# Kernel tuning notes

Hardware: AMD Instinct MI355X
Metric: run time of the kernel (lower is better)

The kernel has to match this reference:

```python
import math
import jax, jax.numpy as jnp
from jax import lax

D_MODEL = 1024
BATCH = 8
SEQ = 2048
DEPTH = 2
DEC_BATCH = 128
DEC_SEQ = 8
PAST_LEN = 2048
PAGE_SIZE = 128

N_EVEN = (DEPTH + 1) // 2
N_ODD = DEPTH // 2
EPS = 1e-6
ROPE_THETA = 10000.0
Q_BLOCK = 128
NEG_INF = -1e30
FORCE = 1e4

RET_HEADS = 4
RET_DK = 64
RET_DV = 128
RET_CHUNK = 128
A_WIDTH = RET_HEADS * RET_DV

NSA_HEADS = 8
NSA_KV_HEADS = 2
NSA_DH = 64
NSA_HPG = NSA_HEADS // NSA_KV_HEADS
B_WIDTH = NSA_HEADS * NSA_DH
L_CMP = 32
CMP_STRIDE = 16
CMP_RATIO = L_CMP // CMP_STRIDE
L_SEL = 64
N_SEL = 8
WINDOW = 512
N_FULL_KV = 4
N_WIN_KV = 2

S5_WIDTH = D_MODEL
S5_GROUP = 16
S5_GROUPS = S5_WIDTH // S5_GROUP
S5_STATE = 64

EVEN_SPLITS = (RET_HEADS * RET_DK, RET_HEADS * RET_DK, A_WIDTH, A_WIDTH, B_WIDTH, 6 * NSA_KV_HEADS * NSA_DH, 3 * NSA_HEADS, B_WIDTH)
EVEN_IN = 2 * RET_HEADS * RET_DK + 2 * A_WIDTH + 2 * B_WIDTH + 6 * NSA_KV_HEADS * NSA_DH + 3 * NSA_HEADS
MIX_EVEN = A_WIDTH + B_WIDTH


def _rmsnorm(x, g):
    xf = x.astype(jnp.float32)
    y = xf * lax.rsqrt(jnp.mean(xf * xf, axis=-1, keepdims=True) + EPS)
    return (y * g.astype(jnp.float32)).astype(x.dtype)


def _rope(x, pos):
    half = x.shape[-1] // 2
    inv = ROPE_THETA ** (-jnp.arange(half, dtype=jnp.float32) / half)
    ang = pos.astype(jnp.float32)[:, None] * inv[None, :]
    cos = jnp.cos(ang)[:, None, :]
    sin = jnp.sin(ang)[:, None, :]
    xf = x.astype(jnp.float32)
    x1, x2 = xf[..., :half], xf[..., half:]
    return jnp.concatenate([x1 * cos - x2 * sin, x2 * cos + x1 * sin], axis=-1).astype(x.dtype)


def _split(x, sizes):
    outs, o = [], 0
    for s in sizes:
        outs.append(x[..., o:o + s])
        o += s
    return outs


def _head_groupnorm(o, g):
    mu = jnp.mean(o, axis=-1, keepdims=True)
    var = jnp.mean(jnp.square(o - mu), axis=-1, keepdims=True)
    y = (o - mu) * lax.rsqrt(var + EPS)
    B, L, H, dv = o.shape
    return y.reshape(B, L, H * dv) * g.astype(jnp.float32)


def _retention(q, k, v, s0):
    f32 = jnp.float32
    q, k, v, s0 = q.astype(f32), k.astype(f32), v.astype(f32), s0.astype(f32)
    B, L, H, dk = q.shape
    dv = v.shape[-1]
    C = min(RET_CHUNK, L)
    n = L // C
    log_g = jnp.log(1.0 - 2.0 ** (-5.0 - jnp.arange(H, dtype=f32)))
    idx = jnp.arange(C, dtype=f32)
    diff = idx[:, None] - idx[None, :]
    causal = diff >= 0
    decay_mat = jnp.exp(jnp.where(causal, diff, 0.0)[None] * log_g[:, None, None]) * causal[None]
    q_decay = jnp.exp((idx + 1.0)[None, :] * log_g[:, None]).T[None, :, :, None]
    k_decay = jnp.exp((C - 1.0 - idx)[None, :] * log_g[:, None]).T[None, :, :, None]
    chunk_decay = jnp.exp(C * log_g)[None, :, None, None]

    def step(S, xs):
        qc, kc, vc = xs
        scores = jnp.einsum('bihd,bjhd->bhij', qc, kc) * decay_mat[None]
        intra = jnp.einsum('bhij,bjhe->bihe', scores, vc)
        cross = jnp.einsum('bihd,bhde->bihe', qc * q_decay, S)
        S_new = S * chunk_decay + jnp.einsum('bjhd,bjhe->bhde', kc * k_decay, vc)
        return S_new, intra + cross

    to_chunks = lambda a: a.reshape(B, n, C, H, a.shape[-1]).transpose(1, 0, 2, 3, 4)
    S_fin, o = lax.scan(step, s0, (to_chunks(q), to_chunks(k), to_chunks(v)))
    o = o.transpose(1, 0, 2, 3, 4).reshape(B, L, H, dv)
    return o, S_fin


def _nsa(q, kv_full, kv_win, gates, cmp_pos, cmp_w):
    f32 = jnp.float32
    B, Tq, H, dh = q.shape
    Tk = kv_full.shape[1]
    Tw = kv_win.shape[1]
    G = NSA_KV_HEADS
    q_pos0 = Tk - Tq
    kw_start = Tk - Tw
    scale = dh ** -0.5

    nh = Tk // CMP_STRIDE
    n_c = nh - CMP_RATIO + 1
    halves = kv_full[:, :nh * CMP_STRIDE, :2].reshape(B, nh, CMP_STRIDE, 2, G, dh)
    comp = None
    for r in range(CMP_RATIO):
        w_r = cmp_w[:, r * CMP_STRIDE:(r + 1) * CMP_STRIDE]
        p_r = cmp_pos[:, r * CMP_STRIDE:(r + 1) * CMP_STRIDE]
        part = jnp.einsum('bnlcgd,clde->bncge', halves, w_r) + jnp.einsum('cld,clde->ce', p_r, w_r)[None, None, :, None, :]
        part = part[:, r:r + n_c]
        comp = part if comp is None else comp + part
    ck, cv = comp[:, :, 0], comp[:, :, 1]
    cmp_end = jnp.arange(n_c, dtype=jnp.int32) * CMP_STRIDE + (L_CMP - 1)

    n_s = -(-Tk // L_SEL)
    tk_pad = n_s * L_SEL
    sel_kv = jnp.pad(kv_full[:, :, 2:4], ((0, 0), (0, tk_pad - Tk), (0, 0), (0, 0), (0, 0)))
    sel_kv = sel_kv.reshape(B, n_s, L_SEL, 2, G, dh).transpose(0, 4, 1, 2, 3, 5)
    ks_blk, vs_blk = sel_kv[..., 0, :], sel_kv[..., 1, :]
    c_start = jnp.arange(n_c, dtype=jnp.int32) * CMP_STRIDE
    s_start = jnp.arange(n_s, dtype=jnp.int32) * L_SEL
    overlap = ((c_start[:, None] < s_start[None, :] + L_SEL) & (s_start[None, :] < c_start[:, None] + L_CMP)).astype(f32)
    n_top = min(N_SEL, n_s)
    blk_ids = jnp.arange(n_s, dtype=jnp.int32)
    bi = jnp.arange(B)[:, None, None, None]
    gi = jnp.arange(G)[None, :, None, None]

    kwp = jnp.pad(kv_win, ((0, 0), (WINDOW, 0), (0, 0), (0, 0), (0, 0)))

    qb = min(Q_BLOCK, Tq)
    nqb = Tq // qb
    qg = q.reshape(B, nqb, qb, G, NSA_HPG, dh).transpose(1, 0, 2, 3, 4, 5)
    gg = gates.reshape(B, nqb, qb, G, NSA_HPG, 3).transpose(1, 0, 2, 3, 4, 5)
    starts = q_pos0 + jnp.arange(nqb, dtype=jnp.int32) * qb

    def block(args):
        qblk, gblk, p0 = args
        tpos = p0 + jnp.arange(qb, dtype=jnp.int32)
        s1 = jnp.einsum('bqghd,bngd->bqghn', qblk, ck).astype(f32) * scale
        vmask = (cmp_end[None, :] <= tpos[:, None])[None, :, None, None, :]
        p1 = jax.nn.softmax(jnp.where(vmask, s1, NEG_INF), axis=-1) * vmask
        o_cmp = jnp.einsum('bqghn,bngd->bqghd', p1.astype(cv.dtype), cv)
        imp = jnp.einsum('bqghn,ns->bqgs', p1, overlap)
        cur = tpos // L_SEL
        forced = (blk_ids[None, :] == 0) | (blk_ids[None, :] == cur[:, None]) | (blk_ids[None, :] == cur[:, None] - 1)
        valid_s = s_start[None, :] <= tpos[:, None]
        score = jnp.where(forced[None, :, None, :], FORCE, imp)
        score = jnp.where(valid_s[None, :, None, :], score, -FORCE)
        _, sel = lax.top_k(score, n_top)
        sel = sel.transpose(0, 2, 1, 3)
        kg = ks_blk[bi, gi, sel].reshape(B, G, qb, n_top * L_SEL, dh)
        vg = vs_blk[bi, gi, sel].reshape(B, G, qb, n_top * L_SEL, dh)
        kpos = (sel[..., None] * L_SEL + jnp.arange(L_SEL, dtype=jnp.int32)).reshape(B, G, qb, n_top * L_SEL)
        m2 = (kpos <= tpos[None, None, :, None]).transpose(0, 2, 1, 3)[:, :, :, None, :]
        s2 = jnp.einsum('bqghd,bgqkd->bqghk', qblk, kg).astype(f32) * scale
        p2 = jax.nn.softmax(jnp.where(m2, s2, NEG_INF), axis=-1)
        o_sel = jnp.einsum('bqghk,bgqkd->bqghd', p2.astype(vg.dtype), vg)
        kwb = lax.dynamic_slice_in_dim(kwp, p0 - kw_start, WINDOW + qb, axis=1)
        kpos_w = p0 - WINDOW + jnp.arange(WINDOW + qb, dtype=jnp.int32)
        m3 = (kpos_w[None, :] <= tpos[:, None]) & (kpos_w[None, :] > tpos[:, None] - WINDOW) & (kpos_w[None, :] >= 0)
        s3 = jnp.einsum('bqghd,bkgd->bqghk', qblk, kwb[:, :, 0]).astype(f32) * scale
        p3 = jax.nn.softmax(jnp.where(m3[None, :, None, None, :], s3, NEG_INF), axis=-1)
        o_win = jnp.einsum('bqghk,bkgd->bqghd', p3.astype(kwb.dtype), kwb[:, :, 1])
        o = gblk[..., 0:1] * o_cmp + gblk[..., 1:2] * o_sel + gblk[..., 2:3] * o_win
        return o.astype(qblk.dtype)

    out = lax.map(block, (qg, gg, starts))
    return out.transpose(1, 0, 2, 3, 4, 5).reshape(B, Tq, H * dh)


def _even_layer(x, pos0, s_ret, kv_past, win_past, norm_g, w_in, w_out, gn_gain, q_norm, k_norm, cmp_pos, cmp_w):
    B, L, _ = x.shape
    pos = pos0 + jnp.arange(L, dtype=jnp.int32)
    h = _rmsnorm(x, norm_g)
    proj = jnp.einsum('bld,de->ble', h, w_in)
    qa, ka, va, za, qn, kvb, gl, zb = _split(proj, EVEN_SPLITS)
    qa = _rope(qa.reshape(B, L, RET_HEADS, RET_DK), pos)
    ka = _rope(ka.reshape(B, L, RET_HEADS, RET_DK), pos) * (RET_DK ** -0.5)
    va = va.reshape(B, L, RET_HEADS, RET_DV)
    oa, s_ret_new = _retention(qa, ka, va, s_ret)
    oa = _head_groupnorm(oa, gn_gain).astype(x.dtype) * jax.nn.silu(za)
    qn = _rope(_rmsnorm(qn.reshape(B, L, NSA_HEADS, NSA_DH), q_norm), pos)
    kvb = kvb.reshape(B, L, 6, NSA_KV_HEADS, NSA_DH)
    k_c = _rope(_rmsnorm(kvb[:, :, 0], k_norm[0]), pos)
    k_s = _rope(_rmsnorm(kvb[:, :, 2], k_norm[1]), pos)
    k_w = _rope(_rmsnorm(kvb[:, :, 4], k_norm[2]), pos)
    full_new = jnp.stack([k_c, kvb[:, :, 1], k_s, kvb[:, :, 3]], axis=2)
    win_new = jnp.stack([k_w, kvb[:, :, 5]], axis=2)
    kv_full = full_new if kv_past is None else jnp.concatenate([kv_past.astype(full_new.dtype), full_new], axis=1)
    kv_win = win_new if win_past is None else jnp.concatenate([win_past.astype(win_new.dtype), win_new], axis=1)
    gates = jax.nn.sigmoid(gl.reshape(B, L, NSA_HEADS, 3))
    ob = _nsa(qn, kv_full, kv_win, gates, cmp_pos, cmp_w) * jax.nn.silu(zb)
    y = x + jnp.einsum('ble,ed->bld', jnp.concatenate([oa, ob], axis=-1), w_out)
    keep = min(WINDOW, kv_win.shape[1])
    return y, s_ret_new, full_new, kv_win[:, kv_win.shape[1] - keep:]


def _complex_affine_combine(e1, e2):
    a1r, a1i, b1r, b1i = e1
    a2r, a2i, b2r, b2i = e2
# ... rest of the reference not shown
```

## Files before the change

### kernel.hip

```cpp
#include <hip/hip_runtime.h>
#include <cstdio>
#include <cstdint>
#include <cmath>
#ifndef MK_N_LAUNCHES
#define MK_N_LAUNCHES 1
#endif
namespace pg8 {
#define PG8_LAS __attribute__((address_space(3)))
typedef unsigned short bf16_t;
typedef short bf16x8 __attribute__((ext_vector_type(8)));
typedef float f32x4 __attribute__((ext_vector_type(4)));
typedef unsigned u32x4 __attribute__((ext_vector_type(4)));
constexpr int BM = 256, BK = 64, HALF = 128, HTB = HALF * BK * 2  , STAGE_BYTES = 8 * HTB, NXCD = 8, WGM = 8;

__host__ __device__ __forceinline__ int lds_byte(int r, int c) { const int st = (r >> 4) * 2 + (c >> 5), rr = r & 15, cc = c & 31, ob = rr * 64 + cc * 2; return st * 1024 + (ob ^ (((ob >> 9) & 1) << 5)); }
__host__ __device__ __forceinline__ void stage_rc(int b, int& R, int& C) { const int st = b / 1024, sb = b % 1024, swz = sb ^ (((sb >> 9) & 1) << 5); R = (st >> 1) * 16 + swz / 64; C = (st & 1) * 32 + (swz % 64) / 2; }
__host__ __device__ __forceinline__ int perm32(int rho) { const int n = rho >> 4, i = rho & 15; return 8 * (i >> 2) + 4 * n + (i & 3); }

struct Unit { int pm, pn; };
struct Gemm { const bf16_t* A; const bf16_t* Bt; int M, N, K; };

struct StaticOrder {
    int nM, nN, nwg, G, c;
    __host__ __device__ void init(int M, int N, int G_, int c_) { nM = M / BM; nN = N / BM; nwg = nM * nN; G = G_; c = c_; }
// ... 650 lines not shown
        if (j < 8) { const float* base = cwin + ((size_t)b * 512 + 64 * j) * 256 + g * 64; at::wave_tile_f32(base, base + 128, 256, KP, VP, lane); }
        else at::wave_tile_new8(KXS + (size_t)4 * 131072 + (size_t)b * 1024 + g * 512, KXS + (size_t)5 * 131072 + (size_t)b * 1024 + g * 512, KP, VP, lane);
        f32x16 p0, p1; at::qkt(p0, p1, KP, qr, r32, hi);
        at::mask_tile(p0, p1, j == 0 ? ql : -1, j == 8 ? ql : 63, hi);
        at::st_update(sw, p0, p1, VP + voff, wsf, r32, hi);
    }
    if (hi == 0) { MM[(0 * 8 + wid) * 32 + r32] = ss.m; MM[(1 * 8 + wid) * 32 + r32] = sw.m; }
    __syncthreads();
    {
        float Ms = -INFINITY, Mw = -INFINITY;
#pragma unroll
        for (int w = 0; w < 8; ++w) { Ms = fmaxf(Ms, MM[(0 * 8 + w) * 32 + r32]); Mw = fmaxf(Mw, MM[(1 * 8 + w) * 32 + r32]); }
        const float fs = __builtin_amdgcn_exp2f(ss.m - Ms), fw = __builtin_amdgcn_exp2f(sw.m - Mw);
        if (hi == 0) { LL[(0 * 8 + wid) * 32 + r32] = ss.l * fs; LL[(1 * 8 + wid) * 32 + r32] = sw.l * fw; }
        LAS float* OPs = (LAS float*)(L + (0 * 8 + wid) * 8192); LAS float* OPw = (LAS float*)(L + (1 * 8 + wid) * 8192);
        if (hi == 0) wsf[r32] = fs;
#pragma unroll
        for (int r = 0; r < 16; ++r) { const int orow = at::crow(r, hi); const float a = wsf[orow]; OPs[orow * 64 + r32] = ss.o[0][r] * a; OPs[orow * 64 + 32 + r32] = ss.o[1][r] * a; }
        if (hi == 0) wsf[32 + r32] = fw;
#pragma unroll
        for (int r = 0; r < 16; ++r) { const int orow = at::crow(r, hi); const float a = wsf[32 + orow]; OPw[orow * 64 + r32] = sw.o[0][r] * a; OPw[orow * 64 + 32 + r32] = sw.o[1][r] * a; }
    }
    __syncthreads();
    {
        const int row = tid >> 4, dq = (tid & 15) * 4;
        f32x4 os = {0.f, 0.f, 0.f, 0.f}, ow = {0.f, 0.f, 0.f, 0.f}; float ls = 0.f, lw = 0.f;
#pragma unroll
        for (int w = 0; w < 8; ++w) { os = os + *(LAS const f32x4*)(L + (0 * 8 + w) * 8192 + (row * 64 + dq) * 4); ow = ow + *(LAS const f32x4*)(L + (1 * 8 + w) * 8192 + (row * 64 + dq) * 4);
            ls += LL[(0 * 8 + w) * 32 + row]; lw += LL[(1 * 8 + w) * 32 + row]; }
        const f32x4 oc = *(LAS const f32x4*)(OC + row * 64 + dq);
        const float w0 = GW[row], w1 = GW[32 + row] / ls, w2 = GW[64 + row] / lw;
        const size_t tok = (size_t)TP + b * 8 + (row >> 2); const int hd = 4 * g + (row & 3);
        const bf16* ZB = WSP(const bf16, WS_ZB); bf16* MIX = WSP(bf16, WS_MIX);
        const u32x2 zr = *(const u32x2*)(ZB + tok * 512 + hd * 64 + dq);
        const float z0 = __uint_as_float(zr.x << 16), z1 = __uint_as_float(zr.x & 0xffff0000u), z2 = __uint_as_float(zr.y << 16), z3 = __uint_as_float(zr.y & 0xffff0000u);
        const float v0 = (w0 * oc[0] + w1 * os[0] + w2 * ow[0]) * siluf_(z0), v1 = (w0 * oc[1] + w1 * os[1] + w2 * ow[1]) * siluf_(z1);
        const float v2 = (w0 * oc[2] + w1 * os[2] + w2 * ow[2]) * siluf_(z2), v3 = (w0 * oc[3] + w1 * os[3] + w2 * ow[3]) * siluf_(z3);
        u32x2 o; o.x = cvt_pk_bf16(v0, v1); o.y = cvt_pk_bf16(v2, v3);
        *(u32x2*)(MIX + tok * 1024 + 512 + hd * 64 + dq) = o;
    }
}
__device__ __forceinline__ float ret_log2g(int h) { return log2f(1.f - exp2f(-5.f - (float)h)); }
__device__ __forceinline__ void ret_r1_unit(Frame& F, int b, int h, int c) {
    UNIT_IDS();
    LAS float* Kd = (LAS float*)F.lds; LAS float* Vl = (LAS float*)(F.lds + 32768);
    const bf16* KA = WSP(const bf16, WS_KA); const bf16* VA = WSP(const bf16, WS_VA);
    const size_t tok0 = (size_t)b * 2048 + 128 * c; const float l2g = ret_log2g(h);
    for (int p = tid; p < 128 * 8; p += 512) { const int j = p >> 3, ch = p & 7; float v[8]; unpack8(*(const u32x4*)(KA + (tok0 + j) * 256 + h * 64 + ch * 8), v);
        const float dec = exp2f((float)(127 - j) * l2g);
        *(LAS f32x4*)(Kd + j * 64 + ch * 8) = (f32x4){v[0] * dec, v[1] * dec, v[2] * dec, v[3] * dec}; *(LAS f32x4*)(Kd + j * 64 + ch * 8 + 4) = (f32x4){v[4] * dec, v[5] * dec, v[6] * dec, v[7] * dec}; }
    for (int p = tid; p < 128 * 16; p += 512) { const int j = p >> 4, ch = p & 15; float v[8]; unpack8(*(const u32x4*)(VA + (tok0 + j) * 512 + h * 128 + ch * 8), v);
        *(LAS f32x4*)(Vl + j * 128 + ch * 8) = (f32x4){v[0], v[1], v[2], v[3]}; *(LAS f32x4*)(Vl + j * 128 + ch * 8 + 4) = (f32x4){v[4], v[5], v[6], v[7]}; }
    __syncthreads();
    const int dvq = tid & 31, dkg = tid >> 5;
    f32x4 acc[4];
#pragma unroll
    for (int i = 0; i < 4; ++i) acc[i] = (f32x4){0.f, 0.f, 0.f, 0.f};
#pragma unroll 4
    for (int j = 0; j < 128; ++j) { const f32x4 kk = *(LAS const f32x4*)(Kd + j * 64 + dkg * 4), vv = *(LAS const f32x4*)(Vl + j * 128 + dvq * 4);
#pragma unroll
        for (int i = 0; i < 4; ++i) acc[i] += kk[i] * vv; }
    float* A = WSP(float, WS_RETA) + ((size_t)(b * 4 + h) * 16 + c) * 8192;
#pragma unroll
    for (int i = 0; i < 4; ++i) *(f32x4*)(A + (dkg * 4 + i) * 128 + dvq * 4) = acc[i];
}
__device__ __forceinline__ void ret_r2_unit(Frame& F, int b, int h, int c) {
    UNIT_IDS(); const int r32 = lane & 31, hi = lane >> 5;
    LAS char* L = (LAS char*)F.lds;
    LAS float* stats = (LAS float*)(L + 65536);
    const bf16* QA = WSP(const bf16, WS_QA); const bf16* KA = WSP(const bf16, WS_KA); const bf16* VA = WSP(const bf16, WS_VA);
    const size_t tok0 = (size_t)b * 2048 + 128 * c; const float l2g = ret_log2g(h);
#pragma unroll
    for (int t = 0; t < 2; ++t) {
        at::st_slot(L + 8192 * t, *(const u32x4*)(KA + (tok0 + 64 * t + lane) * 256 + h * 64 + wid * 8), wid, lane);
#pragma unroll
        for (int i = 0; i < 2; ++i) { const int pid = tid + 512 * i, row = pid >> 4, q = pid & 15;
            *(LAS u32x4*)(L + 16384 + 16384 * t + (q >> 2) * 4096 + row * 64 + (q & 3) * 16) = *(const u32x4*)(VA + (tok0 + 64 * t + row) * 512 + h * 128 + q * 8); }
    }
    {
        const float* A = WSP(const float, WS_RETA) + (size_t)(b * 4 + h) * 16 * 8192; const float cd = exp2f(128.f * l2g);
        f32x4 s[4];
#pragma unroll
        for (int i = 0; i < 4; ++i) s[i] = (f32x4){0.f, 0.f, 0.f, 0.f};
        for (int cc = 0; cc < c; ++cc) {
#pragma unroll
            for (int i = 0; i < 4; ++i) s[i] = s[i] * cd + *(const f32x4*)(A + (size_t)cc * 8192 + 4 * tid + 2048 * i); }
#pragma unroll
        for (int i = 0; i < 4; ++i) { const int e = 4 * tid + 2048 * i, dk = e >> 7, dv = e & 127;
            u32x2 w; w.x = cvt_pk_bf16(s[i][0], s[i][1]); w.y = cvt_pk_bf16(s[i][2], s[i][3]);
            *(LAS u32x2*)(L + 49152 + (dv >> 5) * 4096 + dk * 64 + (dv & 31) * 2) = w; }
        if (c == 15) {
#pragma unroll
            for (int i = 0; i < 4; ++i) { const f32x4 fin = s[i] * cd + *(const f32x4*)(A + (size_t)15 * 8192 + 4 * tid + 2048 * i);
                *(f32x4*)(F.out + O_RETP + (size_t)(b * 4 + h) * 8192 + 4 * tid + 2048 * i) = fin; } }
    }
    __syncthreads();
    const int wq = wid & 3, dvh = wid >> 2, i_row = 32 * wq + r32;
    const int voff = at::vlane_off(lane);
    f32x16 o[2];
#pragma unroll
    for (int r = 0; r < 16; ++r) { o[0][r] = 0.f; o[1][r] = 0.f; }
    const bf16* qrow = QA + (tok0 + i_row) * 256 + h * 64;
    {
        const float qd = exp2f((float)(i_row + 1) * l2g);
        bf16x8 pa[4];
#pragma unroll
        for (int ks = 0; ks < 4; ++ks) {
            const u32x2 lo2 = *(const u32x2*)(qrow + 16 * ks + 4 * hi), hi2 = *(const u32x2*)(qrow + 16 * ks + 8 + 4 * hi);
            u32x4 w; w.x = cvt_pk_bf16(__uint_as_float(lo2.x << 16) * qd, __uint_as_float(lo2.x & 0xffff0000u) * qd); w.y = cvt_pk_bf16(__uint_as_float(lo2.y << 16) * qd, __uint_as_float(lo2.y & 0xffff0000u) * qd);
            w.z = cvt_pk_bf16(__uint_as_float(hi2.x << 16) * qd, __uint_as_float(hi2.x & 0xffff0000u) * qd); w.w = cvt_pk_bf16(__uint_as_float(hi2.y << 16) * qd, __uint_as_float(hi2.y & 0xffff0000u) * qd);
            pa[ks] = __builtin_bit_cast(bf16x8, w); }
        at::pv(o, L + 49152 + dvh * 8192 + voff, pa);
    }
    bf16x8 qr[4];
#pragma unroll
    for (int d0 = 0; d0 < 4; ++d0) qr[d0] = *(const bf16x8*)(qrow + d0 * 16 + hi * 8);
#pragma unroll
    for (int t = 0; t < 2; ++t) {
        if (64 * t <= 32 * wq + 31) {
            f32x16 p0, p1; at::qkt(p0, p1, L + 8192 * t, qr, r32, hi);
#pragma unroll
            for (int r = 0; r < 16; ++r) { const int j0 = 64 * t + at::crow(r, hi), j1 = j0 + 32;
                p0[r] = (i_row >= j0) ? p0[r] * exp2f((float)(i_row - j0) * l2g) : 0.f;
                p1[r] = (i_row >= j1) ? p1[r] * exp2f((float)(i_row - j1) * l2g) : 0.f; }
            bf16x8 pa[4]; at::pack_p(pa, p0, p1);
            at::pv(o, L + 16384 + 16384 * t + dvh * 8192 + voff, pa);
        }
    }
    float sm[16], sq[16];
#pragma unroll
    for (int r = 0; r < 16; ++r) { sm[r] = o[0][r] + o[1][r]; sq[r] = o[0][r] * o[0][r] + o[1][r] * o[1][r]; }
#pragma unroll
    for (int r = 0; r < 16; ++r) {
#pragma unroll
        for (int off = 1; off < 32; off <<= 1) { sm[r] += __shfl_xor(sm[r], off); sq[r] += __shfl_xor(sq[r], off); }
        if (r32 == 0) { stats[(wid * 32 + at::crow(r, hi)) * 2] = sm[r]; stats[(wid * 32 + at::crow(r, hi)) * 2 + 1] = sq[r]; } }
    __syncthreads();
    const float* gn = F.in[11]; const bf16* ZA = WSP(const bf16, WS_ZA); bf16* MIX = WSP(bf16, WS_MIX);
#pragma unroll
    for (int r = 0; r < 16; ++r) { const int row = at::crow(r, hi); const int pw = wid ^ 4;
        const float s1 = sm[r] + stats[(pw * 32 + row) * 2], s2 = sq[r] + stats[(pw * 32 + row) * 2 + 1];
        const float mu = s1 * (1.f / 128.f), var = s2 * (1.f / 128.f) - mu * mu, rstd = 1.f / sqrtf(var + 1e-6f);
        const size_t tok = tok0 + 32 * wq + row;
#pragma unroll
        for (int d0 = 0; d0 < 2; ++d0) { const int ch = h * 128 + 64 * dvh + 32 * d0 + r32;
            const float y = (o[d0][r] - mu) * rstd * gn[ch] * siluf_(bf2f(ZA[tok * 512 + ch]));
            MIX[tok * 1024 + ch] = (bf16)(cvt_pk_bf16(y, 0.f) & 0xffffu); } }
}
__device__ __forceinline__ void ret_sample_unit(Frame& F, int b, int h) {
    UNIT_IDS(); LAS char* L = (LAS char*)F.lds;
    LAS float* part = (LAS float*)L; LAS float* ql = (LAS float*)(L + 65536); LAS float* kl = (LAS float*)(L + 67584); LAS float* vl = (LAS float*)(L + 69632); LAS float* ol = (LAS float*)(L + 73728);
    const bf16* QA = WSP(const bf16, WS_QA); const bf16* KA = WSP(const bf16, WS_KA); const bf16* VA = WSP(const bf16, WS_VA);
    const size_t tok0 = (size_t)TP + b * 8; const float l2g = ret_log2g(h);
    { const int i = tid >> 6, d = tid & 63; ql[i * 64 + d] = bf2f(QA[(tok0 + i) * 256 + h * 64 + d]); kl[i * 64 + d] = bf2f(KA[(tok0 + i) * 256 + h * 64 + d]); }
    for (int p = tid; p < 8 * 128; p += 512) { const int i = p >> 7, d = p & 127; vl[p] = bf2f(VA[(tok0 + i) * 512 + h * 128 + d]); }
    __syncthreads();
    const int dvq = tid & 31, dkg = tid >> 5;
    const float* S0 = F.in[4] + (size_t)(b * 4 + h) * 8192; float* S1 = F.out + O_RETS + (size_t)(b * 4 + h) * 8192;
    f32x4 s[4];
#pragma unroll
    for (int i = 0; i < 4; ++i) s[i] = __builtin_nontemporal_load((const f32x4*)(S0 + (dkg * 4 + i) * 128 + dvq * 4));
#pragma unroll
    for (int t = 0; t < 8; ++t) { const float qd = exp2f((float)(t + 1) * l2g); f32x4 a = {0.f, 0.f, 0.f, 0.f};
#pragma unroll
        for (int i = 0; i < 4; ++i) a += (ql[t * 64 + dkg * 4 + i] * qd) * s[i];
        *(LAS f32x4*)(part + (dkg * 8 + t) * 128 + dvq * 4) = a; }
    const float cd = exp2f(8.f * l2g);
#pragma unroll
    for (int i = 0; i < 4; ++i) { f32x4 n = s[i] * cd;
#pragma unroll
        for (int j = 0; j < 8; ++j) n += (kl[j * 64 + dkg * 4 + i] * exp2f((float)(7 - j) * l2g)) * *(LAS const f32x4*)(vl + j * 128 + dvq * 4);
        *(f32x4*)(S1 + (dkg * 4 + i) * 128 + dvq * 4) = n; }
    __syncthreads();
    {
        const int t = wid;
        float o0 = 0.f, o1 = 0.f;
#pragma unroll
        for (int gq = 0; gq < 16; ++gq) { o0 += part[(gq * 8 + t) * 128 + lane]; o1 += part[(gq * 8 + t) * 128 + 64 + lane]; }
        for (int j = 0; j <= t; ++j) { float d = 0.f;
#pragma unroll 8
            for (int k = 0; k < 64; ++k) d += ql[t * 64 + k] * kl[j * 64 + k];
            d *= exp2f((float)(t - j) * l2g); o0 += d * vl[j * 128 + lane]; o1 += d * vl[j * 128 + 64 + lane]; }
        const float mu = wave_sum(o0 + o1) * (1.f / 128.f); const float var = wave_sum(o0 * o0 + o1 * o1) * (1.f / 128.f) - mu * mu, rstd = 1.f / sqrtf(var + 1e-6f);
        const float* gn = F.in[11]; const bf16* ZA = WSP(const bf16, WS_ZA); bf16* MIX = WSP(bf16, WS_MIX); const size_t tok = tok0 + t;
        const int c0 = h * 128 + lane, c1 = c0 + 64;
        const float y0 = (o0 - mu) * rstd * gn[c0] * siluf_(bf2f(ZA[tok * 512 + c0])), y1 = (o1 - mu) * rstd * gn[c1] * siluf_(bf2f(ZA[tok * 512 + c1]));
        MIX[tok * 1024 + c0] = (bf16)(cvt_pk_bf16(y0, 0.f) & 0xffffu); MIX[tok * 1024 + c1] = (bf16)(cvt_pk_bf16(y1, 0.f) & 0xffffu);
        (void)ol;
    }
}

__device__ __forceinline__ void cmp_unit(Frame& F, int b, int c, bool samp) {
    UNIT_IDS(); const int r32 = lane & 31, hi = lane >> 5;
    LAS char* L = (LAS char*)F.lds;
    const int g = wid >> 2, m = 32 * (wid & 3) + r32;
    const bf16* WCT = WSP(const bf16, WS_WCT) + (size_t)c * 131072;
    const float* srcf = nullptr; const bf16* srcb = nullptr;
    if (samp) { const int page = F.ptab[b * 16 + (m >> 3)]; srcf = F.in[2] + ((size_t)page * 128 + 16 * (m & 7)) * 512 + c * 128 + g * 64 + 8 * hi; }
    else srcb = WSP(const bf16, WS_KXP) + ((size_t)(c * 8 + b) * 2 + g) * 131072 + (size_t)(16 * m) * 64 + 8 * hi;
    f32x16 acc[4];
#pragma unroll
    for (int j = 0; j < 4; ++j)
#pragma unroll
        for (int r = 0; r < 16; ++r) acc[j][r] = 0.f;
#pragma unroll 1
    for (int kc = 0; kc < 2; ++kc) {
        __syncthreads();
#pragma unroll
        for (int i = 0; i < 16; ++i) { const int pid = tid + 512 * i, n = pid >> 6, q = pid & 63;
            *(LAS u32x4*)(L + n * 1040 + q * 16) = *(const u32x4*)(WCT + (size_t)n * 1024 + 512 * kc + q * 8); }
        __syncthreads();
#pragma unroll 4
        for (int ks = 0; ks < 32; ++ks) {
            const int kg = 512 * kc + 16 * ks, l = kg >> 6, d0 = kg & 63;
            bf16x8 a;
            if (samp) { const f32x4 x0 = __builtin_nontemporal_load((const f32x4*)(srcf + (size_t)l * 512 + d0)), x1 = __builtin_nontemporal_load((const f32x4*)(srcf + (size_t)l * 512 + d0 + 4));
                u32x4 w; w.x = cvt_pk_bf16(x0[0], x0[1]); w.y = cvt_pk_bf16(x0[2], x0[3]); w.z = cvt_pk_bf16(x1[0], x1[1]); w.w = cvt_pk_bf16(x1[2], x1[3]); a = __builtin_bit_cast(bf16x8, w); }
            else a = *(const bf16x8*)(srcb + l * 64 + d0);
#pragma unroll
            for (int j = 0; j < 4; ++j) { const bf16x8 bf = *(LAS const bf16x8*)(L + (32 * j + r32) * 1040 + (16 * ks + 8 * hi) * 2); acc[j] = at::mfma32(a, bf, acc[j]); }
        }
    }
    __syncthreads();
    LAS float* P1 = (LAS float*)L;
#pragma unroll
    for (int j = 2; j < 4; ++j)
#pragma unroll
        for (int r = 0; r < 16; ++r) { const int mm = 32 * (wid & 3) + at::crow(r, hi); P1[(g * 128 + mm) * 64 + 32 * (j - 2) + r32] = acc[j][r]; }
    __syncthreads();
    const float* cc = WSP(const float, WS_CCONST) + c * 64;
// ... 115 lines not shown
        CXT[e] = (bf16)(cvt_pk_bf16(k < 64 ? cr * pr - ci * pi : -(cr * pi + ci * pr), 0.f) & 0xffffu); }
    __syncthreads();
}
#define XB_TMO      128
#define XB_XCNT(j)  (256  + 64 * (j))
#define XB_XSUB(j)  (1280 + 64 * (j))
#define XB_XGEN(j)  (2304 + 64 * (j))
#define XB_TOP      3328
#define XB_TOPGEN   3392
#define XCD_BAR_WORDS 3456
#define XB_SPIN_CAP (1u << 18)
__device__ __forceinline__ unsigned xb_ld(unsigned* p)              { return __hip_atomic_load(p, __ATOMIC_RELAXED, __HIP_MEMORY_SCOPE_AGENT); }
__device__ __forceinline__ unsigned xb_add(unsigned* p, unsigned v) { return __hip_atomic_fetch_add(p, v, __ATOMIC_RELAXED, __HIP_MEMORY_SCOPE_AGENT); }
__device__ __forceinline__ unsigned xb_xcc_id() { return (unsigned)__builtin_amdgcn_s_getreg((3 << 11) | 20) & 0xFu; }
#define XB_SPIN(cond, bar) do { unsigned _sp = 0; while (cond) { __builtin_amdgcn_s_sleep(1); \
    if ((++_sp & 255u) == 0u) { if (xb_ld(&(bar)[XB_TMO])) break; if (_sp > XB_SPIN_CAP) { atomicAdd(&(bar)[XB_TMO], 1u); break; } } } } while (0)
struct XcdBarrier { unsigned* bar; unsigned x; volatile LAS unsigned* st; };
__device__ __forceinline__ XcdBarrier xcd_barrier_post(unsigned* bar, volatile LAS unsigned* st) {
    XcdBarrier b; b.bar = bar; b.x = xb_xcc_id(); b.st = st;
    if (threadIdx.x == 0) (void)xb_add(&bar[XB_XCNT(b.x)], 1u);
    return b;
}
__device__ __forceinline__ void xcd_barrier_complete(unsigned* bar, unsigned x, unsigned& nloc, unsigned& nx) {
    const unsigned G = gridDim.x * gridDim.y * gridDim.z;
    unsigned sum, cnt, mine, sp = 0u;
    for (;;) {
        sum = 0u; cnt = 0u; mine = 0u;
#pragma unroll
        for (unsigned j = 0; j < 16; ++j) { const unsigned c = xb_ld(&bar[XB_XCNT(j)]); sum += c; cnt += (c > 0u) ? 1u : 0u; mine = (j == x) ? c : mine; }
        if (sum == G) break;
        __builtin_amdgcn_s_sleep(1);
        if ((++sp & 255u) == 0u) { if (xb_ld(&bar[XB_TMO])) break; if (sp > XB_SPIN_CAP) { atomicAdd(&bar[XB_TMO], 1u); break; } }
    }
    nloc = mine > 0u ? mine : 1u; nx = cnt > 0u ? cnt : 1u;
}
__device__ __forceinline__ void xcd_barrier(const XcdBarrier& b) {
    asm volatile("s_waitcnt vmcnt(0)" ::: "memory");
    __syncthreads();
    if (threadIdx.x == 0) {
        unsigned* bar = b.bar;
        __builtin_amdgcn_s_waitcnt(0);
        unsigned nloc = b.st[0], nx = b.st[1];
        if (nloc == 0u) { xcd_barrier_complete(bar, b.x, nloc, nx); b.st[0] = nloc; b.st[1] = nx; }
        const unsigned old = xb_add(&bar[XB_XSUB(b.x)], 1u);
        const unsigned gen = old / nloc;
        if (old + 1u == (gen + 1u) * nloc) {
            __builtin_amdgcn_fence(__ATOMIC_RELEASE, "agent");
            asm volatile("s_waitcnt vmcnt(0)" ::: "memory");
            const unsigned og = xb_add(&bar[XB_TOP], 1u);
            const unsigned tg = og / nx;
            if (og + 1u == (tg + 1u) * nx) xb_add(&bar[XB_TOPGEN], 1u);
            else XB_SPIN(xb_ld(&bar[XB_TOPGEN]) == tg, bar);
            __builtin_amdgcn_fence(__ATOMIC_ACQUIRE, "agent");
            xb_add(&bar[XB_XGEN(b.x)], 1u);
            asm volatile("s_waitcnt vmcnt(0)" ::: "memory");
        } else {
            XB_SPIN(xb_ld(&bar[XB_XGEN(b.x)]) == gen, bar);
            __builtin_amdgcn_fence(__ATOMIC_ACQUIRE, "agent");
            asm volatile("s_waitcnt vmcnt(0)" ::: "memory");
        }
    }
    __syncthreads();
}

__device__ __forceinline__ int l0_src_col(int np) { const int pn = np >> 8, bj = (np >> 7) & 1, wc = (np >> 5) & 3, j = np & 31, rc = 256 * pn + 64 * wc + 32 * bj + j;
    return rc < 2816 ? rc : rc < 3328 ? rc + 24 : rc < 3352 ? rc - 3328 + 2816 : -1; }
__device__ __forceinline__ void p0_transpose_item(const float* W, const float* W2, int K, int N, bf16* WT, int nblk, int kind, const float* gain, LAS float* scr, int item, int lane) {
    const int kb = item / nblk, nb = item % nblk, k0 = 64 * kb, n0 = 32 * nb;
    const int np = n0 + (lane & 31); int sc = np; const float* Ws = W;
    if (kind == 1) sc = l0_src_col(np);
    else if (kind == 2) { const int pn = np >> 8, bj = (np >> 7) & 1, wc = (np >> 5) & 3, j = np & 31; sc = 128 * pn + 32 * wc + j; Ws = bj ? W2 : W; }
#pragma unroll 8
    for (int i = 0; i < 32; ++i) { const int kk = 2 * i + (lane >> 5); float v = 0.f; if (sc >= 0) { v = Ws[(size_t)(k0 + kk) * N + sc]; if (gain) v *= gain[k0 + kk]; } scr[kk * 33 + (lane & 31)] = v; }
    asm volatile("s_waitcnt lgkmcnt(0)" ::: "memory");
    const int c = lane & 7;
#pragma unroll
    for (int j = 0; j < 4; ++j) { const int n = (lane >> 3) + 8 * j; const LAS float* s = scr + (8 * c) * 33 + n;
        u32x4 o; o.x = cvt_pk_bf16(s[0 * 33], s[1 * 33]); o.y = cvt_pk_bf16(s[2 * 33], s[3 * 33]); o.z = cvt_pk_bf16(s[4 * 33], s[5 * 33]); o.w = cvt_pk_bf16(s[6 * 33], s[7 * 33]);
        *(u32x4*)(WT + (size_t)(n0 + n) * K + k0 + 8 * c) = o; }
    asm volatile("s_waitcnt lgkmcnt(0)" ::: "memory");
}
__device__ __forceinline__ void p0_prologue(Frame& F) {
    const int tid = F.tid, lane = F.lane;
    if (blockIdx.x < 64) s5_tables(F, (int)blockIdx.x);
    __syncthreads();
    LAS float* scr = (LAS float*)(F.lds + F.wave * 16384);
    const int gw = (int)blockIdx.x * NWAVES + F.wave, NGW = F.G * NWAVES;
    constexpr int I0 = 16 * 112, IO0 = 16 * 32, I1 = 16 * 64, IG = 16 * 64, IO1 = 16 * 32;
    for (int it = gw; it < I0 + IO0 + I1 + IG + IO1; it += NGW) {
        int r = it;
        if (r < I0) { p0_transpose_item(F.in[9], nullptr, 1024, 3352, WSP(bf16, WS_W0T), 112, 1, F.in[8], scr, r, lane); continue; } r -= I0;
        if (r < IO0) { p0_transpose_item(F.in[10], nullptr, 1024, 1024, WSP(bf16, WS_WO0T), 32, 0, nullptr, scr, r, lane); continue; } r -= IO0;
        if (r < I1) { p0_transpose_item(F.in[17], nullptr, 1024, 2048, WSP(bf16, WS_W1T), 64, 0, F.in[16], scr, r, lane); continue; } r -= I1;
        if (r < IG) { p0_transpose_item(F.in[26], F.in[27], 1024, 1024, WSP(bf16, WS_WGT), 64, 2, nullptr, scr, r, lane); continue; } r -= IG;
        p0_transpose_item(F.in[28], nullptr, 1024, 1024, WSP(bf16, WS_WO1T), 32, 0, nullptr, scr, r, lane);
    }
    for (int m = gw; m < TT; m += NGW) {
        const float* xrow = m < TP ? F.in[0] + (size_t)m * 1024 : F.in[1] + (size_t)(m - TP) * 1024;
        const f32x4* xr = (const f32x4*)xrow + lane; f32x4 v[4]; float s = 0.f;
#pragma unroll
        for (int j = 0; j < 4; ++j) { v[j] = xr[64 * j]; s += (v[j].x * v[j].x + v[j].y * v[j].y) + (v[j].z * v[j].z + v[j].w * v[j].w); }
        const float rstd = 1.f / sqrtf(wave_sum(s) * (1.f / 1024.f) + 1e-6f);
        u32x2* o8 = (u32x2*)(WSP(bf16, WS_H0) + (size_t)m * 1024) + lane;
#pragma unroll
        for (int j = 0; j < 4; ++j) { u32x2 w; w.x = cvt_pk_bf16(v[j].x * rstd, v[j].y * rstd); w.y = cvt_pk_bf16(v[j].z * rstd, v[j].w * rstd); o8[64 * j] = w; }
    }
    const int gt = (int)blockIdx.x * 512 + tid, NGT = F.G * 512;
    for (int e = gt; e < 2056 * 32; e += NGT) { const int pos = e >> 5, i = e & 31; const float inv = (float)exp(-(double)i * (9.210340371976184 / 32.0)); const float ang = (float)pos * inv; float s, c; sincos_d((double)ang, s, c);
        WSP(float, WS_ROPEC)[e] = c; WSP(float, WS_ROPES)[e] = s; }
    for (int e = gt; e < 2 * 128 * 1024; e += NGT) { const int c = e >> 17, n = (e >> 10) & 127, k = e & 1023, r = n >> 6, ee = n & 63, l = k >> 6, d = k & 63;
        WSP(bf16, WS_WCT)[e] = (bf16)(cvt_pk_bf16(F.in[15][(((size_t)c * 32 + 16 * r + l) * 64 + d) * 64 + ee], 0.f) & 0xffffu); }
    for (int o = gw; o < 128; o += NGW) { const int c = o >> 6, e = o & 63; float s = 0.f;
        for (int k = lane; k < 2048; k += 64) s += F.in[14][(size_t)c * 2048 + k] * F.in[15][((size_t)c * 2048 + k) * 64 + e];
        s = wave_sum(s); if (lane == 0) WSP(float, WS_CCONST)[o] = s; }
    { const f32x4* src = (const f32x4*)F.in[3]; f32x4* dst = (f32x4*)(F.out + O_WINS);
      for (int e = gt; e < 128 * 504 * 64; e += NGT) { const int bb = e / (504 * 64), rem = e - bb * (504 * 64); dst[(size_t)bb * 512 * 64 + rem] = __builtin_nontemporal_load(src + (size_t)bb * 512 * 64 + 8 * 64 + rem); } }
}

constexpr int N_PHASES = 9;
#ifndef MK_N_LAUNCHES
#define MK_N_LAUNCHES 9
#endif
struct Args { const void* in[29]; float* out; unsigned char* ws; int ph_lo, ph_hi; };
__global__ void __launch_bounds__(NWAVES * 64, 2) mega_fwd(Args args) {
    extern __shared__ __attribute__((aligned(16))) unsigned char lds[];
    Frame F;
    F.lds = (LAS unsigned char*)lds; F.MISC = (volatile LAS unsigned*)(F.lds + MISC_OFF);
    F.tid = threadIdx.x; F.lane = F.tid & 63; F.wave = __builtin_amdgcn_readfirstlane(F.tid >> 6); F.G = gridDim.x;
#pragma unroll
    for (int i = 0; i < 29; ++i) F.in[i] = (const float*)args.in[i];
    F.ptab = (const int*)args.in[7]; F.out = args.out; F.ws = args.ws; F.ctl = (gu32*)(args.ws + WS_CTL);
    for (int u = F.tid; u < 128; u += NWAVES * 64) F.MISC[u] = 0u;
    __syncthreads();
    XcdBarrier bar; bar.bar = (unsigned*)(F.ctl + CW_BAR); bar.x = 0; bar.st = nullptr;
    if (MK_N_LAUNCHES == 1) bar = xcd_barrier_post((unsigned*)(F.ctl + CW_BAR), F.MISC + 8);
    const int lo = args.ph_lo, hi = args.ph_hi;
#ifdef ONLY_PHASE
#define IN(k) ((k) == ONLY_PHASE && lo <= (k) && (k) < hi)
#else
#define IN(k) (lo <= (k) && (k) < hi)
#endif
#define SEAM(k) do { if (IN(k) && IN((k) + 1)) xcd_barrier(bar); } while (0)
    LAS unsigned char* ring = F.lds;

    if (IN(0)) { p0_prologue(F);
#if defined(DUP_PHASE) && DUP_PHASE == 0
        __syncthreads(); p0_prologue(F);
#endif
    }
    SEAM(0);
    if (IN(1)) {
        pg8::Gemm g{WSP(const pg8::bf16_t, WS_H0), WSP(const pg8::bf16_t, WS_W0T), TT, 3584, 1024}; pg8::StaticOrder S; S.init(TT, 3584, F.G, (int)blockIdx.x);
        pg8::EpiL0 E{WSP(bf16, WS_QA), WSP(bf16, WS_KA), WSP(bf16, WS_VA), WSP(bf16, WS_ZA), WSP(bf16, WS_QN), WSP(bf16, WS_ZB), WSP(bf16, WS_KXP), WSP(bf16, WS_KXS), WSP(float, WS_GATES), F.out,
                     WSP(const float, WS_ROPEC), WSP(const float, WS_ROPES), F.in[12], F.in[13]};
        pg8::gemm_phase<pg8::EpiL0, pg8::StaticOrder, true, true>(ring, g, S, E);
#if defined(DUP_PHASE) && DUP_PHASE == 1
        __syncthreads(); pg8::gemm_phase<pg8::EpiL0, pg8::StaticOrder, true, true>(ring, g, S, E);
#endif
    }
    SEAM(1);
    if (IN(2)) {
#if defined(DUP_PHASE) && DUP_PHASE == 2
        for (int rep = 0; rep < 2; ++rep)
        for (;;) { const int it = wq_next(F, rep ? 4 : 0); if (it >= 256 + 16 + 512 + 512) break;
#else
        for (;;) { const int it = wq_next(F, 0); if (it >= 256 + 16 + 512 + 512) break;
#endif
            if (it < 256) cmp_unit(F, it >> 1, it & 1, true);
            else if (it < 272) cmp_unit(F, (it - 256) >> 1, (it - 256) & 1, false);
            else if (it < 784) { const int u = it - 272; ret_r1_unit(F, u >> 6, (u >> 4) & 3, u & 15); }
            else { const int u = it - 784; ret_sample_unit(F, u >> 2, u & 3); } }
    }
    SEAM(2);
    if (IN(3)) {
#if defined(DUP_PHASE) && DUP_PHASE == 3
        for (int rep = 0; rep < 2; ++rep)
        for (;;) { const int it = wq_next(F, rep ? 5 : 1); if (it >= 256 + 256 + 256 + 512) break;
#else
        for (;;) { const int it = wq_next(F, 1); if (it >= 256 + 256 + 256 + 512) break;
#endif
#if defined(DUP_PHASE) && DUP_PHASE == 3 && defined(DUP3_KIND)
            const int kmask = rep ? DUP3_KIND : 7;
#else
            const int kmask = 7;
#endif
            if (it < 256 || (it >= 512 && it < 768)) { const int u = it < 256 ? it : it - 256; const int c = 31 - (u >> 4), bg = u & 15;
                if (kmask & 1) nsa_prompt_unit(F, bg >> 1, bg & 1, c); }
            else if (it < 512) { const int u = it - 256;
                if (kmask & 2) nsa_sample_unit(F, u >> 1, u & 1); }
            else { const int u = it - 768;
                if (kmask & 4) ret_r2_unit(F, u >> 6, (u >> 4) & 3, u & 15); } }
    }
    SEAM(3);
    if (IN(4)) {
        pg8::Gemm g{WSP(const pg8::bf16_t, WS_MIX), WSP(const pg8::bf16_t, WS_WO0T), TT, 1024, 1024}; pg8::StaticOrder S; S.init(TT, 1024, F.G, (int)blockIdx.x);
        pg8::EpiOut0 E{F.in[0], F.in[1], F.out + O_Y, WSP(bf16, WS_Y0B), (float*)(F.ctl + CW_SS)};
        pg8::gemm_phase<pg8::EpiOut0, pg8::StaticOrder, true, true>(ring, g, S, E);
    }
    SEAM(4);
    if (IN(5)) {
        pg8::Gemm g{WSP(const pg8::bf16_t, WS_Y0B), WSP(const pg8::bf16_t, WS_W1T), TT, 2048, 1024}; pg8::StaticOrder S; S.init(TT, 2048, F.G, (int)blockIdx.x);
        pg8::EpiL1 E{(const float*)(F.ctl + CW_SS), WSP(bf16, WS_U), WSP(bf16, WS_Z1)};
        pg8::gemm_phase<pg8::EpiL1, pg8::StaticOrder, true, true>(ring, g, S, E);
#if defined(DUP_PHASE) && DUP_PHASE == 5
        __syncthreads(); pg8::gemm_phase<pg8::EpiL1, pg8::StaticOrder, true, true>(ring, g, S, E);
#endif
    }
    SEAM(5);
    if (IN(6)) {
#if defined(DUP_PHASE) && DUP_PHASE == 6
        for (int rep = 0; rep < 2; ++rep)
        for (;;) { const int it = wq_next(F, rep ? 6 : 2); if (it >= 576) break;
#else
        for (;;) { const int it = wq_next(F, 2); if (it >= 576) break;
#endif
            if (it < 512) s5_unit(F, it & 63, it >> 6, false); else s5_unit(F, it - 512, 0, true); }
    }
    SEAM(6);
    if (IN(7)) {
        pg8::Gemm g{WSP(const pg8::bf16_t, WS_YG), WSP(const pg8::bf16_t, WS_WGT), TT, 2048, 1024}; pg8::StaticOrder S; S.init(TT, 2048, F.G, (int)blockIdx.x);
        pg8::EpiGLU E{WSP(const bf16, WS_Z1), WSP(bf16, WS_V1)};
        pg8::gemm_phase<pg8::EpiGLU, pg8::StaticOrder, true, true>(ring, g, S, E);
#if defined(DUP_PHASE) && DUP_PHASE == 7
        __syncthreads(); pg8::gemm_phase<pg8::EpiGLU, pg8::StaticOrder, true, true>(ring, g, S, E);
#endif
    }
    SEAM(7);
    if (IN(8)) {
        pg8::Gemm g{WSP(const pg8::bf16_t, WS_V1), WSP(const pg8::bf16_t, WS_WO1T), TT, 1024, 1024}; pg8::StaticOrder S; S.init(TT, 1024, F.G, (int)blockIdx.x);
        pg8::EpiFinal E{F.out + O_Y};
        pg8::gemm_phase<pg8::EpiFinal, pg8::StaticOrder, true, true>(ring, g, S, E);
    }
#undef IN
#undef SEAM
}

extern "C" void kernel_launch(void* const* d_in, const int* in_sizes, int n_in, void* d_out, int out_size, void* d_ws, size_t ws_size, hipStream_t stream) {
    static int grid = 0;
    if (grid == 0) {
        if (n_in != 29 || out_size != (int)O_END || ws_size < WS_END) { fprintf(stderr, "kernel_launch: unexpected shapes (n_in %d, out %d, ws %zu); nothing launched\n", n_in, out_size, ws_size); grid = -1; return; }
        int dev = 0, cus = 0, per_cu = 0;
        if (hipGetDevice(&dev) != hipSuccess || hipDeviceGetAttribute(&cus, hipDeviceAttributeMultiprocessorCount, dev) != hipSuccess) { grid = -1; return; }
        if (hipFuncSetAttribute((const void*)mega_fwd, hipFuncAttributeMaxDynamicSharedMemorySize, LDS_BYTES) != hipSuccess) { fprintf(stderr, "kernel_launch: hipFuncSetAttribute failed\n"); grid = -1; return; }
        if (hipOccupancyMaxActiveBlocksPerMultiprocessor(&per_cu, (const void*)mega_fwd, NWAVES * 64, LDS_BYTES) != hipSuccess || per_cu < 1) { fprintf(stderr, "kernel_launch: occupancy query says %d\n", per_cu); per_cu = 1; }
        (void)hipGetLastError();
        grid = cus;
    }
    if (grid < 0) return;
    (void)hipMemsetAsync((char*)d_ws + WS_CTL, 0, CTL_ZERO_BYTES, stream);
    Args a{};
    for (int i = 0; i < 29; ++i) a.in[i] = d_in[i];
    a.out = (float*)d_out; a.ws = (unsigned char*)d_ws;
    if (MK_N_LAUNCHES == 1) {
        a.ph_lo = 0; a.ph_hi = N_PHASES;
// ... 8 lines not shown
```

Measured before the change: 1.167 ms.

## Move S5 tables and window copy into phase-2 work queue; vectorize retention epilogue

Moves the S5 table construction and the sliding-window cache copy out of the phase-0 prologue and into the dynamic work queue of phase 2, so they are load-balanced alongside the compress and retention units. The retention chunk-state prefix sum now loads four chunks per iteration with precomputed decay weights, which exposes more memory-level parallelism. The retention group-norm/gate epilogue stages normalized values in LDS and writes 16-byte vectors instead of scalar bf16 stores. Adds LDS staging usage and changes the decay accumulation order, which slightly alters rounding. It also adds a debug EXTRA_BAR option.

```diff
diff --git a/kernel.hip b/kernel.hip
--- a/kernel.hip
+++ b/kernel.hip
@@ -756,9 +756,17 @@
         f32x4 s[4];
 #pragma unroll
         for (int i = 0; i < 4; ++i) s[i] = (f32x4){0.f, 0.f, 0.f, 0.f};
-        for (int cc = 0; cc < c; ++cc) {
-#pragma unroll
-            for (int i = 0; i < 4; ++i) s[i] = s[i] * cd + *(const f32x4*)(A + (size_t)cc * 8192 + 4 * tid + 2048 * i); }
+#pragma unroll 1
+        for (int cc0 = 0; cc0 < c; cc0 += 4) {
+            f32x4 t[4][4]; float w[4];
+#pragma unroll
+            for (int j = 0; j < 4; ++j) { const int cc = cc0 + j < c ? cc0 + j : c - 1; w[j] = cc0 + j < c ? exp2f(128.f * l2g * (float)(c - 1 - cc)) : 0.f;
+#pragma unroll
+                for (int i = 0; i < 4; ++i) t[j][i] = *(const f32x4*)(A + (size_t)cc * 8192 + 4 * tid + 2048 * i); }
+#pragma unroll
+            for (int j = 0; j < 4; ++j)
+#pragma unroll
+                for (int i = 0; i < 4; ++i) s[i] += w[j] * t[j][i]; }
 #pragma unroll
         for (int i = 0; i < 4; ++i) { const int e = 4 * tid + 2048 * i, dk = e >> 7, dv = e & 127;
             u32x2 w; w.x = cvt_pk_bf16(s[i][0], s[i][1]); w.y = cvt_pk_bf16(s[i][2], s[i][3]);
@@ -811,15 +819,20 @@
         if (r32 == 0) { stats[(wid * 32 + at::crow(r, hi)) * 2] = sm[r]; stats[(wid * 32 + at::crow(r, hi)) * 2 + 1] = sq[r]; } }
     __syncthreads();
     const float* gn = F.in[11]; const bf16* ZA = WSP(const bf16, WS_ZA); bf16* MIX = WSP(bf16, WS_MIX);
+    LAS float* stg = (LAS float*)(L + 73728 + 8192 * wid);
 #pragma unroll
     for (int r = 0; r < 16; ++r) { const int row = at::crow(r, hi); const int pw = wid ^ 4;
         const float s1 = sm[r] + stats[(pw * 32 + row) * 2], s2 = sq[r] + stats[(pw * 32 + row) * 2 + 1];
         const float mu = s1 * (1.f / 128.f), var = s2 * (1.f / 128.f) - mu * mu, rstd = 1.f / sqrtf(var + 1e-6f);
-        const size_t tok = tok0 + 32 * wq + row;
-#pragma unroll
-        for (int d0 = 0; d0 < 2; ++d0) { const int ch = h * 128 + 64 * dvh + 32 * d0 + r32;
-            const float y = (o[d0][r] - mu) * rstd * gn[ch] * siluf_(bf2f(ZA[tok * 512 + ch]));
-            MIX[tok * 1024 + ch] = (bf16)(cvt_pk_bf16(y, 0.f) & 0xffffu); } }
+        stg[row * 64 + r32] = (o[0][r] - mu) * rstd; stg[row * 64 + 32 + r32] = (o[1][r] - mu) * rstd; }
+#pragma unroll
+    for (int i = 0; i < 4; ++i) { const int row = i * 8 + (lane >> 3), ch = lane & 7; const size_t tok = tok0 + 32 * wq + row; const int cb = h * 128 + 64 * dvh + ch * 8;
+        float z[8], v[8]; unpack8(*(const u32x4*)(ZA + tok * 512 + cb), z);
+        const f32x4 x0 = *(LAS const f32x4*)(stg + row * 64 + ch * 8), x1 = *(LAS const f32x4*)(stg + row * 64 + ch * 8 + 4);
+        const f32x4 g0 = *(const f32x4*)(gn + cb), g1 = *(const f32x4*)(gn + cb + 4);
+#pragma unroll
+        for (int j = 0; j < 4; ++j) { v[j] = x0[j] * g0[j] * siluf_(z[j]); v[4 + j] = x1[j] * g1[j] * siluf_(z[4 + j]); }
+        *(u32x4*)(MIX + tok * 1024 + cb) = pack8(v); }
 }
 __device__ __forceinline__ void ret_sample_unit(Frame& F, int b, int h) {
     UNIT_IDS(); LAS char* L = (LAS char*)F.lds;
@@ -1101,8 +1114,6 @@
 }
 __device__ __forceinline__ void p0_prologue(Frame& F) {
     const int tid = F.tid, lane = F.lane;
-    if (blockIdx.x < 64) s5_tables(F, (int)blockIdx.x);
-    __syncthreads();
     LAS float* scr = (LAS float*)(F.lds + F.wave * 16384);
     const int gw = (int)blockIdx.x * NWAVES + F.wave, NGW = F.G * NWAVES;
     constexpr int I0 = 16 * 112, IO0 = 16 * 32, I1 = 16 * 64, IG = 16 * 64, IO1 = 16 * 32;
@@ -1132,10 +1143,17 @@
     for (int o = gw; o < 128; o += NGW) { const int c = o >> 6, e = o & 63; float s = 0.f;
         for (int k = lane; k < 2048; k += 64) s += F.in[14][(size_t)c * 2048 + k] * F.in[15][((size_t)c * 2048 + k) * 64 + e];
         s = wave_sum(s); if (lane == 0) WSP(float, WS_CCONST)[o] = s; }
-    { const f32x4* src = (const f32x4*)F.in[3]; f32x4* dst = (f32x4*)(F.out + O_WINS);
-      for (int e = gt; e < 128 * 504 * 64; e += NGT) { const int bb = e / (504 * 64), rem = e - bb * (504 * 64); dst[(size_t)bb * 512 * 64 + rem] = __builtin_nontemporal_load(src + (size_t)bb * 512 * 64 + 8 * 64 + rem); } }
-}
-
+}
+
+__device__ __forceinline__ void wincopy_item(Frame& F, int bb) {
+    const f32x4* src = (const f32x4*)F.in[3] + (size_t)bb * 512 * 64 + 8 * 64; f32x4* dst = (f32x4*)(F.out + O_WINS) + (size_t)bb * 512 * 64;
+    for (int e = F.tid; e < 504 * 64; e += 512 * 4) {
+        f32x4 v[4];
+#pragma unroll
+        for (int j = 0; j < 4; ++j) if (e + 512 * j < 504 * 64) v[j] = __builtin_nontemporal_load(src + e + 512 * j);
+#pragma unroll
+        for (int j = 0; j < 4; ++j) if (e + 512 * j < 504 * 64) __builtin_nontemporal_store(v[j], dst + e + 512 * j); }
+}
 constexpr int N_PHASES = 9;
 #ifndef MK_N_LAUNCHES
 #define MK_N_LAUNCHES 9
@@ -1159,7 +1177,11 @@
 #else
 #define IN(k) (lo <= (k) && (k) < hi)
 #endif
+#ifdef EXTRA_BAR
+#define SEAM(k) do { if (IN(k) && IN((k) + 1)) { xcd_barrier(bar); xcd_barrier(bar); } } while (0)
+#else
 #define SEAM(k) do { if (IN(k) && IN((k) + 1)) xcd_barrier(bar); } while (0)
+#endif
     LAS unsigned char* ring = F.lds;
 
     if (IN(0)) { p0_prologue(F);
@@ -1181,14 +1203,16 @@
     if (IN(2)) {
 #if defined(DUP_PHASE) && DUP_PHASE == 2
         for (int rep = 0; rep < 2; ++rep)
-        for (;;) { const int it = wq_next(F, rep ? 4 : 0); if (it >= 256 + 16 + 512 + 512) break;
+        for (;;) { const int it = wq_next(F, rep ? 4 : 0); if (it >= 256 + 16 + 512 + 512 + 64 + 128) break;
 #else
-        for (;;) { const int it = wq_next(F, 0); if (it >= 256 + 16 + 512 + 512) break;
+        for (;;) { const int it = wq_next(F, 0); if (it >= 256 + 16 + 512 + 512 + 64 + 128) break;
 #endif
             if (it < 256) cmp_unit(F, it >> 1, it & 1, true);
             else if (it < 272) cmp_unit(F, (it - 256) >> 1, (it - 256) & 1, false);
             else if (it < 784) { const int u = it - 272; ret_r1_unit(F, u >> 6, (u >> 4) & 3, u & 15); }
-            else { const int u = it - 784; ret_sample_unit(F, u >> 2, u & 3); } }
+            else if (it < 1296) { const int u = it - 784; ret_sample_unit(F, u >> 2, u & 3); }
+            else if (it < 1360) s5_tables(F, it - 1296);
+            else wincopy_item(F, it - 1360); }
     }
     SEAM(2);
     if (IN(3)) {
```

Result: faster. 1.134 ms (-2.9%).
